# Kernel optimization log

Hardware: AMD Instinct MI355X
Metric: run time of the kernel (lower is better)

The kernel has to match this reference:

```python
import jax
import jax.numpy as jnp
from jax import lax

D_MODEL = 1024
BATCH = 4
SEQ = 8192
DEPTH = 2

GRID_W = 64
CTX_LEN = 256
N_MIXERS = 2
N_ATTN_LAYERS = (DEPTH + N_MIXERS - 1) // N_MIXERS
N_RWKV_LAYERS = DEPTH // N_MIXERS
N_MOD = 6
NORM_EPS = 1e-6

N_HEADS = 16
N_KV_HEADS = 4
HEAD_DIM = D_MODEL // N_HEADS
Q_DIM = N_HEADS * HEAD_DIM
KV_DIM = N_KV_HEADS * HEAD_DIM
ROPE_THETA = 10000.0
Q_BLOCK = 128

RWKV_HEAD = 64
RWKV_HEADS = D_MODEL // RWKV_HEAD
DECAY_LORA = 64
AAA_LORA = 64
GATE_LORA = 160
GN_EPS = 64e-5
N_DIRS = 2

D_FF = 2816
CONV_W = 3


def rms_norm(x):
    xf = x.astype(jnp.float32)
    return (xf * lax.rsqrt(jnp.mean(xf * xf, axis=-1, keepdims=True) + NORM_EPS)).astype(x.dtype)


def modulate(x, shift, scale):
    return rms_norm(x) * (1.0 + scale) + shift


def centred_shift(x):
    xp = jnp.pad(x, ((0, 0), (1, 1), (0, 0)))
    return 0.5 * (xp[:, :-2] + xp[:, 2:])


def centred_dwconv(x, w, b):
    t = x.shape[1]
    p = CONV_W // 2
    xp = jnp.pad(x, ((0, 0), (p, p), (0, 0)))
    return sum(w[j] * xp[:, j:j + t] for j in range(CONV_W)) + b


def axial_rope_tables(n_tokens):
    rows = n_tokens // GRID_W
    row = jnp.repeat(jnp.arange(rows, dtype=jnp.float32), GRID_W)
    col = jnp.tile(jnp.arange(GRID_W, dtype=jnp.float32), rows)
    n_freq = HEAD_DIM // 4
    inv_freq = ROPE_THETA ** (-jnp.arange(n_freq, dtype=jnp.float32) / n_freq)
    ang = jnp.concatenate([row[:, None] * inv_freq, col[:, None] * inv_freq], axis=-1)
    return jnp.cos(ang), jnp.sin(ang)


def apply_rope(x, cos, sin):
    xp = x.reshape(*x.shape[:-1], HEAD_DIM // 2, 2)
    x0, x1 = xp[..., 0], xp[..., 1]
    c = cos[None, :, None, :].astype(x.dtype)
    s = sin[None, :, None, :].astype(x.dtype)
    return jnp.stack([x0 * c - x1 * s, x0 * s + x1 * c], axis=-1).reshape(x.shape)


def gqa_attend(q, k, v):
    s = jnp.einsum('bqhgd,bkhd->bhgqk', q, k).astype(jnp.float32) * (HEAD_DIM ** -0.5)
    p = jax.nn.softmax(s, axis=-1).astype(v.dtype)
    return jnp.einsum('bhgqk,bkhd->bqhgd', p, v)


def attention_mixer(h_lat, h_ctx, w_qkv, q_gain, k_gain, w_o, cos, sin, need_ctx_out):
    n_group = N_HEADS // N_KV_HEADS

    def project(h):
        b, t, _ = h.shape
        q, k, v = jnp.split(h @ w_qkv, [Q_DIM, Q_DIM + KV_DIM], axis=-1)
        q = rms_norm(q.reshape(b, t, N_HEADS, HEAD_DIM)) * q_gain
        k = rms_norm(k.reshape(b, t, N_KV_HEADS, HEAD_DIM)) * k_gain
        return q, k, v.reshape(b, t, N_KV_HEADS, HEAD_DIM)

    q_l, k_l, v_l = project(h_lat)
    q_c, k_c, v_c = project(h_ctx)
    q_l = apply_rope(q_l, cos, sin)
    k_l = apply_rope(k_l, cos, sin)
    k_all = jnp.concatenate([k_c, k_l], axis=1)
    v_all = jnp.concatenate([v_c, v_l], axis=1)

    b, s, _ = h_lat.shape
    n_blk = s // Q_BLOCK
    q_blk = jnp.moveaxis(q_l.reshape(b, n_blk, Q_BLOCK, N_KV_HEADS, n_group, HEAD_DIM), 1, 0)
    o_l = lax.map(lambda qb: gqa_attend(qb, k_all, v_all), q_blk)
    o_l = jnp.moveaxis(o_l, 0, 1).reshape(b, s, Q_DIM) @ w_o

    o_c = None
    if need_ctx_out:
        c_len = h_ctx.shape[1]
        o_c = gqa_attend(q_c.reshape(b, c_len, N_KV_HEADS, n_group, HEAD_DIM), k_c, v_c)
        o_c = o_c.reshape(b, c_len, Q_DIM) @ w_o
    return o_l, o_c


def rwkv_heads(t):
    return t.reshape(t.shape[0], t.shape[1], RWKV_HEADS, RWKV_HEAD)


def l2_normalize(x):
    xf = x.astype(jnp.float32)
    return (xf / jnp.maximum(jnp.sqrt(jnp.sum(xf * xf, axis=-1, keepdims=True)), 1e-12)).astype(x.dtype)


def wkv7_scan(state0, decay, k, v, a, b, r, reverse):
    emit = r is not None
    seq = (decay, k, v, a, b) + ((r,) if emit else ())
    xs = tuple(jnp.moveaxis(t, 1, 0) for t in seq)

    def step(S, inp):
        d_t, k_t, v_t, a_t, b_t = inp[:5]
        sa = jnp.einsum('bhvk,bhk->bhv', S, a_t)
        S = S * d_t[:, :, None, :] + sa[..., None] * b_t[:, :, None, :] + v_t[..., None] * k_t[:, :, None, :]
        y = jnp.einsum('bhvk,bhk->bhv', S, inp[5]) if emit else None
        return S, y

    S, ys = lax.scan(step, state0, xs, reverse=reverse)
    return S, (jnp.moveaxis(ys, 0, 1) if emit else None)


def rwkv7_mixer(h_lat, h_ctx, mu, w_r, w_k, w_v, w_o, decay_w0, decay_w1, decay_w2,
                aaa_a0, aaa_a1, aaa_a2, gate_g1, gate_g2, k_k, k_a, r_k, gn_w, gn_b, need_ctx_out):
    def scan_inputs(h):
        xx = centred_shift(h) - h
        xw, xk, xv, xa = (h + xx * mu[i] for i in (1, 2, 3, 4))
        k = xk @ w_k
        v = rwkv_heads(xv @ w_v)
        kk = l2_normalize(rwkv_heads(k * k_k))
        dirs = []
        for d in range(N_DIRS):
            w_log = -jax.nn.softplus(-(decay_w0[d] + jnp.tanh(xw @ decay_w1[d]) @ decay_w2[d])) - 0.5
            a = jax.nn.sigmoid(aaa_a0[d] + (xa @ aaa_a1[d]) @ aaa_a2[d])
            decay = rwkv_heads(jnp.exp(-jnp.exp(w_log)))
            k_d = rwkv_heads(k * (1.0 + (a - 1.0) * k_a))
            dirs.append((decay, k_d, -kk, kk * rwkv_heads(a)))
        return xx, v, dirs

    def receptance(h, xx):
        return rwkv_heads((h + xx * mu[0]) @ w_r)

    def readout(h, xx, r, v, dirs, y):
        b, t, _ = h.shape
        mean = jnp.mean(y, axis=-1, keepdims=True)
        var = jnp.mean(jnp.square(y - mean), axis=-1, keepdims=True)
        y_n = ((y - mean) * lax.rsqrt(var + GN_EPS)).reshape(b, t, D_MODEL).astype(h.dtype) * gn_w + gn_b
        bonus = sum(jnp.sum(r * k_d * r_k, axis=-1, keepdims=True) for (_, k_d, _, _) in dirs) * v
        g = jax.nn.sigmoid((h + xx * mu[5]) @ gate_g1) @ gate_g2
        return ((y_n + bonus.reshape(b, t, D_MODEL)) * g) @ w_o

    b = h_lat.shape[0]
    xx_c, v_c, dirs_c = scan_inputs(h_ctx)
    xx_l, v_l, dirs_l = scan_inputs(h_lat)
    r_c = receptance(h_ctx, xx_c) if need_ctx_out else None
    r_l = receptance(h_lat, xx_l)
    state0 = jnp.zeros((b, RWKV_HEADS, RWKV_HEAD, RWKV_HEAD), jnp.float32)
    ys_l, ys_c = [], []
    for d in range(N_DIRS):
        reverse = d == 1
        dec_c, kd_c, a_c, b_c = dirs_c[d]
        s_ctx, y_c = wkv7_scan(state0, dec_c, kd_c, v_c, a_c, b_c, r_c, reverse)
        dec_l, kd_l, a_l, b_l = dirs_l[d]
        _, y_l = wkv7_scan(s_ctx, dec_l, kd_l, v_l, a_l, b_l, r_l, reverse)
        ys_l.append(y_l)
        ys_c.append(y_c)
    o_l = readout(h_lat, xx_l, r_l, v_l, dirs_l, sum(ys_l))
    o_c = readout(h_ctx, xx_c, r_c, v_c, dirs_c, sum(ys_c)) if need_ctx_out else None
    return o_l, o_c


def conv_ffn(h, w_up, conv_w, conv_b, w_down):
    u = centred_dwconv(h @ w_up, conv_w, conv_b)
    gate, val = jnp.split(u, 2, axis=-1)
    return (jax.nn.silu(gate) * val) @ w_down


def setup_inputs(seed: int = 0) -> dict:
    key = jax.random.key(seed)
    ks = iter(jax.random.split(key, 40))
    D = D_MODEL

    def nrm(shape, scale):
        return jax.random.normal(next(ks), shape, jnp.float32) * scale

    def gain(shape):
        return 1.0 + nrm(shape, 0.05)

    return {
        'x': nrm((BATCH, SEQ, D), 1.0),
        'c': nrm((BATCH, D), 1.0),
        'ctx': nrm((BATCH, CTX_LEN, D), 1.0),
        'c_ctx': nrm((D,), 1.0),
        'ada_w': nrm((DEPTH, D, N_MOD * D), 0.5 * D ** -0.5),
        'ada_b': nrm((DEPTH, N_MOD * D), 0.02),
        'attn_w_qkv': nrm((N_ATTN_LAYERS, D, Q_DIM + 2 * KV_DIM), D ** -0.5),
        'attn_q_gain': gain((N_ATTN_LAYERS, HEAD_DIM)),
        'attn_k_gain': gain((N_ATTN_LAYERS, HEAD_DIM)),
        'attn_w_o': nrm((N_ATTN_LAYERS, Q_DIM, D), Q_DIM ** -0.5),
        'rwkv_mu': jax.random.uniform(next(ks), (N_RWKV_LAYERS, 6, D), jnp.float32),
        'rwkv_w_r': nrm((N_RWKV_LAYERS, D, D), D ** -0.5),
        'rwkv_w_k': nrm((N_RWKV_LAYERS, D, D), D ** -0.5),
        'rwkv_w_v': nrm((N_RWKV_LAYERS, D, D), D ** -0.5),
        'rwkv_w_o': nrm((N_RWKV_LAYERS, D, D), D ** -0.5),
        'rwkv_decay_w0': jax.random.uniform(next(ks), (N_RWKV_LAYERS, N_DIRS, D), jnp.float32, minval=-7.0, maxval=-2.0),
        'rwkv_decay_w1': nrm((N_RWKV_LAYERS, N_DIRS, D, DECAY_LORA), D ** -0.5),
        'rwkv_decay_w2': nrm((N_RWKV_LAYERS, N_DIRS, DECAY_LORA, D), 0.1 * DECAY_LORA ** -0.5),
        'rwkv_aaa_a0': nrm((N_RWKV_LAYERS, N_DIRS, D), 0.1),
        'rwkv_aaa_a1': nrm((N_RWKV_LAYERS, N_DIRS, D, AAA_LORA), D ** -0.5),
        'rwkv_aaa_a2': nrm((N_RWKV_LAYERS, N_DIRS, AAA_LORA, D), 0.1 * AAA_LORA ** -0.5),
        'rwkv_gate_g1': nrm((N_RWKV_LAYERS, D, GATE_LORA), D ** -0.5),
        'rwkv_gate_g2': nrm((N_RWKV_LAYERS, GATE_LORA, D), GATE_LORA ** -0.5),
        'rwkv_k_k': 0.85 + nrm((N_RWKV_LAYERS, D), 0.05),
        'rwkv_k_a': gain((N_RWKV_LAYERS, D)),
        'rwkv_r_k': nrm((N_RWKV_LAYERS, RWKV_HEADS, RWKV_HEAD), 0.1),
        'rwkv_gn_w': gain((N_RWKV_LAYERS, D)),
        'rwkv_gn_b': nrm((N_RWKV_LAYERS, D), 0.02),
        'ffn_w_up': nrm((DEPTH, D, 2 * D_FF), D ** -0.5),
        'ffn_conv_w': nrm((DEPTH, CONV_W, 2 * D_FF), CONV_W ** -0.5),
        'ffn_conv_b': nrm((DEPTH, 2 * D_FF), 0.02),
        'ffn_w_down': nrm((DEPTH, D_FF, D), D_FF ** -0.5),
        'final_gain': gain((D,)),
    }


def reference(x, c, ctx, c_ctx, ada_w, ada_b, attn_w_qkv, attn_q_gain, attn_k_gain, attn_w_o,
              rwkv_mu, rwkv_w_r, rwkv_w_k, rwkv_w_v, rwkv_w_o, rwkv_decay_w0, rwkv_decay_w1, rwkv_decay_w2,
              rwkv_aaa_a0, rwkv_aaa_a1, rwkv_aaa_a2, rwkv_gate_g1, rwkv_gate_g2, rwkv_k_k, rwkv_k_a, rwkv_r_k,
              rwkv_gn_w, rwkv_gn_b, ffn_w_up, ffn_conv_w, ffn_conv_b, ffn_w_down, final_gain):
    cos, sin = axial_rope_tables(x.shape[1])
    x_lat, x_ctx = x, ctx
    for i in range(DEPTH):
        ctx_out = i < DEPTH - 1
        j = i // N_MIXERS
        mod_l = (jax.nn.silu(c) @ ada_w[i] + ada_b[i])[:, None, :]
        mod_c = (jax.nn.silu(c_ctx) @ ada_w[i] + ada_b[i])[None, None, :]
        sh1_l, sc1_l, g1_l, sh2_l, sc2_l, g2_l = jnp.split(mod_l, N_MOD, axis=-1)
        sh1_c, sc1_c, g1_c, sh2_c, sc2_c, g2_c = jnp.split(mod_c, N_MOD, axis=-1)
        h_l = modulate(x_lat, sh1_l, sc1_l)
        h_c = modulate(x_ctx, sh1_c, sc1_c)
        if i % N_MIXERS == 0:
            y_l, y_c = attention_mixer(h_l, h_c, attn_w_qkv[j], attn_q_gain[j], attn_k_gain[j], attn_w_o[j],
# ... rest of the reference not shown
```

## Files before the change

kernel.hip:

```cpp
#include <hip/hip_runtime.h>
#include <hip/hip_cooperative_groups.h>
#include <cstdio>
#include <cstdint>
namespace cg = cooperative_groups;

typedef unsigned short u16;
typedef _Float16 f16;
using bf16x8 = __attribute__((ext_vector_type(8))) short;
using f32x16 = __attribute__((ext_vector_type(16))) float;
using f32x4 = __attribute__((ext_vector_type(4))) float;
using u32x4 = __attribute__((ext_vector_type(4))) unsigned;
#define DI __device__ __forceinline__
DI u32x4 mk4(unsigned a, unsigned b, unsigned c, unsigned d) { u32x4 r; r[0] = a; r[1] = b; r[2] = c; r[3] = d; return r; }

constexpr int TL = 32768;
constexpr int TCX = 1024;
constexpr int MR = 33792;
constexpr int DM = 1024;
constexpr int DFF = 2816;
constexpr int NKEY = 8448;
constexpr int NPHASE = 18;
#define XB_CU(j)    (4096 + (j))
#define XB_N0       8192
#define XB_N1       8256
// ... 147 lines not shown
DI void acc_to_lds(float* Cs, const f32x4 (&acc)[4][4]) {
  __syncthreads();
  epi_direct(acc, [&](int r, int c, float v) { CS(r, c) = v; });
  __syncthreads();
}

struct TJob { const float* src; int srcK, srcN; u16* dst; int ld, koff; const float* mu; int Kpad, Npad; };
DI TJob get_job(const Params& p, int j) {
  TJob t; t.mu = nullptr; t.koff = 0;
  auto set = [&](const float* s, int K, int N, u16* d, int ld) { t.src = s; t.srcK = K; t.srcN = N; t.dst = d; t.ld = ld; t.Kpad = K; t.Npad = N; };
  switch (j) {
    case 4: set(p.w_qkv, 1024, 1536, p.qkv_t, 1024); break;
    case 5: set(p.w_o, 1024, 1024, p.wo_t, 1024); break;
    case 0: set(p.f_up, 1024, 5632, p.up_t, 1024); break;
    case 1: set(p.f_up + (size_t)1024 * 5632, 1024, 5632, p.up_t + (size_t)5632 * 1024, 1024); break;
    case 2: set(p.f_down, 2816, 1024, p.down_t, 2816); break;
    case 3: set(p.f_down + (size_t)2816 * 1024, 2816, 1024, p.down_t + (size_t)1024 * 2816, 2816); break;
    case 6: set(p.rw_r, 1024, 1024, p.rr_t, 2048); break;
    case 7: set(p.rw_r, 1024, 1024, p.rr_t, 2048); t.mu = p.mu + 0 * 1024; t.koff = 1024; break;
    case 8: set(p.rw_k, 1024, 1024, p.rk_t, 2048); break;
    case 9: set(p.rw_k, 1024, 1024, p.rk_t, 2048); t.mu = p.mu + 2 * 1024; t.koff = 1024; break;
    case 10: set(p.rw_v, 1024, 1024, p.rv_t, 2048); break;
    case 11: set(p.rw_v, 1024, 1024, p.rv_t, 2048); t.mu = p.mu + 3 * 1024; t.koff = 1024; break;
    case 12: set(p.rw_o, 1024, 1024, p.ro_t, 1024); break;
    case 13: set(p.dw1, 1024, 64, p.w1_t, 2048); break;
    case 14: set(p.dw1, 1024, 64, p.w1_t, 2048); t.mu = p.mu + 1 * 1024; t.koff = 1024; break;
    case 15: set(p.dw1 + 1024 * 64, 1024, 64, p.w1_t + 64 * 2048, 2048); break;
    case 16: set(p.dw1 + 1024 * 64, 1024, 64, p.w1_t + 64 * 2048, 2048); t.mu = p.mu + 1 * 1024; t.koff = 1024; break;
    case 17: set(p.a1, 1024, 64, p.a1_t, 2048); break;
    case 18: set(p.a1, 1024, 64, p.a1_t, 2048); t.mu = p.mu + 4 * 1024; t.koff = 1024; break;
    case 19: set(p.a1 + 1024 * 64, 1024, 64, p.a1_t + 64 * 2048, 2048); break;
    case 20: set(p.a1 + 1024 * 64, 1024, 64, p.a1_t + 64 * 2048, 2048); t.mu = p.mu + 4 * 1024; t.koff = 1024; break;
    case 21: set(p.g1, 1024, 160, p.g1_t, 2048); t.Npad = 256; break;
    case 22: set(p.g1, 1024, 160, p.g1_t, 2048); t.Npad = 256; t.mu = p.mu + 5 * 1024; t.koff = 1024; break;
    case 23: set(p.dw2, 64, 1024, p.w2_t, 64); break;
    case 24: set(p.dw2 + 64 * 1024, 64, 1024, p.w2_t + 1024 * 64, 64); break;
    case 25: set(p.a2, 64, 1024, p.a2_t, 64); break;
    case 26: set(p.a2 + 64 * 1024, 64, 1024, p.a2_t + 1024 * 64, 64); break;
    default: set(p.g2, 160, 1024, p.g2_t, 192); t.Kpad = 192; break;
  }
  return t;
}
constexpr int NJOBS = 28;
DI int job_tiles(const TJob& t) { return ((t.Kpad + 63) >> 6) * ((t.Npad + 63) >> 6); }

DI void phase_prep(const Params& p, char* smem) {
  const int tid = threadIdx.x;
  const int ttiles = 7024;
  const int n_mod = 2 * 24 * 8;
  const int n_rope = 1024;
  const int total = ttiles + n_mod + n_rope;
  float* tile = (float*)smem;
  if (blockIdx.x == 0) for (int e = tid; e < 4096; e += 256) p.zero[e] = 0;
  {
    auto decode = [&](int item, TJob& t, int& kt, int& nt) {
      int rem = item, j = 0;
      t = get_job(p, 0);
      while (true) { int n = job_tiles(t); if (rem < n) break; rem -= n; ++j; t = get_job(p, j); }
      const int ntn = (t.Npad + 63) >> 6;
      kt = rem / ntn; nt = rem % ntn;
    };
    auto load_tile = [&](const TJob& t, int kt, int nt, float (&v)[16]) {
#pragma unroll
      for (int i = 0; i < 16; ++i) {
        const int kl = i * 4 + (tid >> 6), nl = tid & 63;
        const int k = kt * 64 + kl, n = nt * 64 + nl;
        float x = 0.f;
        if (k < t.srcK && n < t.srcN) { x = t.src[(size_t)k * t.srcN + n]; if (t.mu) x *= t.mu[k]; }
        v[i] = x;
      }
    };
    TJob tc, tn; int ktc = 0, ntc = 0, ktn = 0, ntn_ = 0;
    float vc[16], vn[16];
    int item = blockIdx.x;
    if (item < ttiles) { decode(item, tc, ktc, ntc); load_tile(tc, ktc, ntc, vc); }
    for (; item < ttiles; item += gridDim.x) {
      const int nxt = item + gridDim.x;
      if (nxt < ttiles) { decode(nxt, tn, ktn, ntn_); load_tile(tn, ktn, ntn_, vn); }
      __syncthreads();
#pragma unroll
      for (int i = 0; i < 16; ++i) tile[(i * 4 + (tid >> 6)) * 65 + (tid & 63)] = vc[i];
      __syncthreads();
#pragma unroll
      for (int i = 0; i < 16; ++i) {
        const int nl = i * 4 + (tid >> 6), kl = tid & 63;
        const int k = ktc * 64 + kl, n = ntc * 64 + nl;
        if (k < tc.Kpad && n < tc.Npad) tc.dst[(size_t)n * tc.ld + tc.koff + k] = f2bf(tile[kl * 65 + nl]);
      }
      if (nxt < ttiles) {
        tc = tn; ktc = ktn; ntc = ntn_;
#pragma unroll
        for (int i = 0; i < 16; ++i) vc[i] = vn[i];
      }
    }
  }
  int first_other = ttiles + (int)blockIdx.x;
  for (int item = first_other; item < total; item += gridDim.x) {
    if (false) {
    } else if (item < ttiles + n_mod) {
      const int it = item - ttiles;
      const int layer = it / 192, cc = (it % 192) / 8, kc = it % 8;
      float* sil = (float*)smem;
      __syncthreads();
      for (int e = tid; e < 640; e += 256) {
        const int j = e >> 7, k = kc * 128 + (e & 127);
        const float v = j < 4 ? p.c[j * 1024 + k] : p.c_ctx[k];
        sil[e] = v / (1.f + __expf(-v));
      }
      __syncthreads();
      const int col = cc * 256 + tid;
      float a0 = 0, a1 = 0, a2 = 0, a3 = 0, a4 = 0;
      const float* w = p.ada_w + ((size_t)layer * 1024 + kc * 128) * 6144 + col;
#pragma unroll 16
      for (int k = 0; k < 128; ++k) {
        const float wv = w[(size_t)k * 6144];
        a0 += sil[k] * wv; a1 += sil[128 + k] * wv; a2 += sil[256 + k] * wv; a3 += sil[384 + k] * wv; a4 += sil[512 + k] * wv;
      }
      float* mp = p.modpart + ((size_t)(layer * 8 + kc) * 5) * 6144 + col;
      mp[0] = a0; mp[6144] = a1; mp[2 * 6144] = a2; mp[3 * 6144] = a3; mp[4 * 6144] = a4;
    } else {
      const int e = (item - ttiles - n_mod) * 256 + tid;
      const int s = e >> 5, pr = e & 31;
      const int f = pr & 15;
      const float inv_freq = powf(10000.f, -(float)f / 16.f);
      const float pos = (pr < 16) ? (float)(s >> 6) : (float)(s & 63);
      const float ang = pos * inv_freq;
      float sn, cs;
      sincosf(ang, &sn, &cs);
      p.rope[e * 2] = cs; p.rope[e * 2 + 1] = sn;
    }
  }
}

DI void phase_modreduce(const Params& p) {
  const int n = 2 * 5 * 6144;
  for (int e = blockIdx.x * 256 + threadIdx.x; e < n; e += gridDim.x * 256) {
    const int layer = e / (5 * 6144), r = e % (5 * 6144), col = r % 6144;
    float s = p.ada_b[layer * 6144 + col];
    for (int kc = 0; kc < 8; ++kc) s += p.modpart[(size_t)(layer * 8 + kc) * 5 * 6144 + r];
    p.modv[e] = s;
  }
}

template <bool FROM_INPUT>
DI void phase_modulate(const Params& p, int layer, int which, int nrows) {
  const int lane = threadIdx.x & 63;
  const int gw = blockIdx.x * 4 + (threadIdx.x >> 6), nw = gridDim.x * 4;
  auto load_row = [&](int row, float4 (&v)[4]) {
    const float* src = FROM_INPUT ? xin_ptr(p, row) : resid_ptr(p, row);
#pragma unroll
    for (int i = 0; i < 4; ++i) v[i] = *(const float4*)(src + i * 256 + lane * 4);
  };
  float4 v[4], vn[4];
  int row = gw;
  if (row < nrows) load_row(row, v);
  for (; row < nrows; row += nw) {
    const int nxt = row + nw;
    if (nxt < nrows) load_row(nxt, vn);
    const float* mv = p.modv + ((size_t)layer * 5 + midx_of(row)) * 6144 + which * 3072;
    float ss = 0.f;
#pragma unroll
    for (int i = 0; i < 4; ++i) ss += v[i].x * v[i].x + v[i].y * v[i].y + v[i].z * v[i].z + v[i].w * v[i].w;
    ss = wave_sum(ss);
    const float rinv = rsqrtf(ss * (1.f / 1024.f) + 1e-6f);
#pragma unroll
    for (int i = 0; i < 4; ++i) {
      const int col = i * 256 + lane * 4;
      const float4 sh = *(const float4*)(mv + col);
      const float4 sc = *(const float4*)(mv + 1024 + col);
      uint2 o;
      o.x = pack2(v[i].x * rinv * (1.f + sc.x) + sh.x, v[i].y * rinv * (1.f + sc.y) + sh.y);
      o.y = pack2(v[i].z * rinv * (1.f + sc.z) + sh.z, v[i].w * rinv * (1.f + sc.w) + sh.w);
      *(uint2*)(p.H + (size_t)row * DM + col) = o;
    }
#pragma unroll
    for (int i = 0; i < 4; ++i) v[i] = vn[i];
  }
}

DI void modrow(const Params& p, int row, bool valid, int lane, float (&h)[16]) {
  if (!valid) {
#pragma unroll
    for (int i = 0; i < 16; ++i) h[i] = 0.f;
    return;
  }
  const float* src = resid_ptr(p, row);
  const float* mv = p.modv + ((size_t)1 * 5 + midx_of(row)) * 6144;
  float ss = 0.f;
#pragma unroll
  for (int i = 0; i < 4; ++i) {
    const float4 v = *(const float4*)(src + i * 256 + lane * 4);
    h[i * 4 + 0] = v.x; h[i * 4 + 1] = v.y; h[i * 4 + 2] = v.z; h[i * 4 + 3] = v.w;
    ss += v.x * v.x + v.y * v.y + v.z * v.z + v.w * v.w;
  }
  ss = wave_sum(ss);
  const float rinv = rsqrtf(ss * (1.f / 1024.f) + 1e-6f);
#pragma unroll
  for (int i = 0; i < 4; ++i) {
    const int col = i * 256 + lane * 4;
    const float4 sh = *(const float4*)(mv + col);
    const float4 sc = *(const float4*)(mv + 1024 + col);
    h[i * 4 + 0] = h[i * 4 + 0] * rinv * (1.f + sc.x) + sh.x;
    h[i * 4 + 1] = h[i * 4 + 1] * rinv * (1.f + sc.y) + sh.y;
    h[i * 4 + 2] = h[i * 4 + 2] * rinv * (1.f + sc.z) + sh.z;
    h[i * 4 + 3] = h[i * 4 + 3] * rinv * (1.f + sc.w) + sh.w;
  }
}
DI void phase_rwkv_shift(const Params& p) {
  const int lane = threadIdx.x & 63;
  const int gw = blockIdx.x * 4 + (threadIdx.x >> 6), nw = gridDim.x * 4;
  const int nitems = MR / 8;
  for (int item = gw; item < nitems; item += nw) {
    const int r0 = item * 8;
    int sb, T;
    if (r0 < TL) { sb = r0 & ~8191; T = 8192; } else { sb = TL + ((r0 - TL) & ~255); T = 256; }
    float hm[16], hc[16], hn[16];
    modrow(p, r0 - 1, r0 - 1 >= sb, lane, hm);
    modrow(p, r0, true, lane, hc);
    for (int j = 0; j < 8; ++j) {
      const int row = r0 + j;
      modrow(p, row + 1, row + 1 < sb + T, lane, hn);
#pragma unroll
      for (int i = 0; i < 4; ++i) {
        const int col = i * 256 + lane * 4;
        float xx[4];
#pragma unroll
        for (int e = 0; e < 4; ++e) xx[e] = 0.5f * (hm[i * 4 + e] + hn[i * 4 + e]) - hc[i * 4 + e];
        uint2 o, o2;
        o.x = pack2(hc[i * 4 + 0], hc[i * 4 + 1]); o.y = pack2(hc[i * 4 + 2], hc[i * 4 + 3]);
        o2.x = pack2(xx[0], xx[1]); o2.y = pack2(xx[2], xx[3]);
        *(uint2*)(p.H + (size_t)row * DM + col) = o;
        *(uint2*)(p.XX + (size_t)row * DM + col) = o2;
      }
#pragma unroll
      for (int i = 0; i < 16; ++i) { hm[i] = hc[i]; hc[i] = hn[i]; }
    }
  }
}

DI void phase_qkv(const Params& p, char* smem) {
  float* Cs = (float*)smem;
  const int tid = threadIdx.x;
  int g0, gend, gstep; work_range(264 * 12, g0, gend, gstep);
  for (int tile = g0; tile < gend; tile += gstep) {
    int mt, nt; band_decode(tile, 264, 12, mt, nt);
    const int m0 = mt * 128;
    f32x4 acc[4][4];
    gemm_mainloop(smem, 1, 1024,
                  [&](int r, int) { return (const u16*)(p.H + (size_t)(m0 + r) * DM); },
                  [&](int c) { return (const u16*)(p.qkv_t + (size_t)(nt * 128 + c) * 1024); }, acc);
    acc_to_lds(Cs, acc);
    const bool isctx = m0 >= TL;
    const int b = isctx ? (m0 - TL) >> 8 : m0 >> 13;
    const int t0 = isctx ? (m0 - TL) & 255 : m0 & 8191;
    if (nt < 10) {
      const int lane = tid & 63, wave = tid >> 6;
      const int hh = lane >> 5, pr = lane & 31;
      const bool isq = nt < 8;
      const float* gain = isq ? p.q_gain : p.k_gain;
      const float qs = isq ? 0.125f * 1.4426950408889634f : 1.f;
      const float g0 = gain[2 * pr] * qs, g1 = gain[2 * pr + 1] * qs;
      u16* dstb;
      size_t tstride = 64;
      if (isq) {
        const int head = nt * 2 + hh;
        dstb = isctx ? p.QC + ((size_t)(b * 16 + head) * 256 + t0) * 64 : p.Q + ((size_t)(b * 16 + head) * 8192 + t0) * 64;
      } else {
        const int kh = (nt - 8) * 2 + hh;
        dstb = p.Kb + ((size_t)(b * 4 + kh) * NKEY + (isctx ? t0 : 256 + t0)) * 64;
      }
#pragma unroll 4
      for (int rr = 0; rr < 32; ++rr) {
        const int r = wave * 32 + rr;
        const float2 v = *(const float2*)&CS(r, 2 * lane);
        float ss = v.x * v.x + v.y * v.y;
        ss = sum32(ss);
        const float rinv = rsqrtf(ss * (1.f / 64.f) + 1e-6f);
        float x0 = v.x * rinv * g0, x1 = v.y * rinv * g1;
        if (!isctx) {
          const float2 cssn = *(const float2*)(p.rope + ((size_t)(t0 + r) * 32 + pr) * 2);
          const float y0 = x0 * cssn.x - x1 * cssn.y, y1 = x0 * cssn.y + x1 * cssn.x;
          x0 = y0; x1 = y1;
        }
        *(unsigned*)(dstb + (size_t)r * tstride + 2 * pr) = pack2(x0, x1);
      }
    } else {
      const int keybase = (isctx ? t0 : 256 + t0);
      for (int j = 0; j < 4; ++j) {
        const int item = tid + 256 * j;
        const int d = item & 63, hh = (item >> 6) & 1, rg = item >> 7;
        const int kh = (nt - 10) * 2 + hh;
        float v[16];
#pragma unroll
        for (int i = 0; i < 16; ++i) v[i] = CS(rg * 16 + i, hh * 64 + d);
        u16* dst = p.Vt + ((size_t)(b * 4 + kh) * 64 + d) * NKEY + keybase + rg * 16;
        *(u32x4*)(dst) = mk4(pack2(v[0], v[1]), pack2(v[2], v[3]), pack2(v[8], v[9]), pack2(v[10], v[11]));
        *(u32x4*)(dst + 8) = mk4(pack2(v[4], v[5]), pack2(v[6], v[7]), pack2(v[12], v[13]), pack2(v[14], v[15]));
      }
    }
  }
}

DI void phase_attn(const Params& p, char* smem) {
  u16* Ks = (u16*)smem;
  u16* Vs = Ks + 64 * 64;
  const int tid = threadIdx.x, lane = tid & 63, wave = tid >> 6;
  const int sw = (lane >> 1) & 7, hsel = lane >> 5;
  float mq = 0.f, mk = 0.f;
  for (int d = 0; d < 64; ++d) { mq = fmaxf(mq, fabsf(p.q_gain[d])); mk = fmaxf(mk, fabsf(p.k_gain[d])); }
  const float c0 = 0.125f * 1.4426950408889634f * 64.f * mq * mk * 1.02f + 0.5f;
  f32x16 negc;
#pragma unroll
  for (int i = 0; i < 16; ++i) negc[i] = -c0;
  int ga, gae, gs, gc, gce, gs2;
  work_range(4096, ga, gae, gs);
  work_range(128, gc, gce, gs2);
  const int n_lat = ga < gae ? (gae - ga + gs - 1) / gs : 0;
  const int n_ctx = gc < gce ? (gce - gc + gs2 - 1) / gs2 : 0;
  for (int wi = 0; wi < n_lat + n_ctx; ++wi) {
    const int item = wi < n_lat ? ga + wi * gs : 4096 + gc + (wi - n_lat) * gs2;
    int b, kvh, qb, nkt;
    const u16* qbase;
    size_t orow;
    const int head_g = wave;
    if (item < 4096) {
      b = item >> 10; kvh = (item >> 8) & 3; qb = item & 255; nkt = NKEY / 64;
      qbase = p.Q + ((size_t)(b * 16 + kvh * 4 + head_g) * 8192 + qb * 32) * 64;
      orow = (size_t)b * 8192 + qb * 32;
    } else {
      const int j = item - 4096;
      b = j >> 5; kvh = (j >> 3) & 3; qb = j & 7; nkt = 4;
      qbase = p.QC + ((size_t)(b * 16 + kvh * 4 + head_g) * 256 + qb * 32) * 64;
      orow = (size_t)TL + b * 256 + qb * 32;
    }
    const int head = kvh * 4 + head_g;
    bf16x8 qf[4];
#pragma unroll
    for (int ks = 0; ks < 4; ++ks) qf[ks] = *(const bf16x8*)(qbase + (lane & 31) * 64 + ks * 16 + hsel * 8);
    const u16* kg = p.Kb + (size_t)(b * 4 + kvh) * NKEY * 64;
    const u16* vg = p.Vt + (size_t)(b * 4 + kvh) * 64 * NKEY;
    f32x16 oacc[2];
#pragma unroll
    for (int i = 0; i < 16; ++i) { oacc[0][i] = 0.f; oacc[1][i] = 0.f; }
    f32x2 ls2 = {0.f, 0.f};
    u32x4 rk[2], rv[2];
#pragma unroll
    for (int q = 0; q < 2; ++q) {
      const int ch = tid + 256 * q;
      rk[q] = *(const u32x4*)(kg + (size_t)ch * 8);
      rv[q] = *(const u32x4*)(vg + (size_t)(ch >> 3) * NKEY + (ch & 7) * 8);
    }
    for (int kt = 0; kt < nkt; ++kt) {
      __syncthreads();
#pragma unroll
      for (int q = 0; q < 2; ++q) {
        const int ch = tid + 256 * q;
        const int row = ch >> 3, cc = ch & 7;
        const int pc = cc ^ ((row >> 1) & 7);
        *(u32x4*)(Ks + row * 64 + pc * 8) = rk[q];
        *(u32x4*)(Vs + row * 64 + pc * 8) = rv[q];
      }
      __syncthreads();
      if (kt + 1 < nkt) {
#pragma unroll
        for (int q = 0; q < 2; ++q) {
          const int ch = tid + 256 * q;
          rk[q] = *(const u32x4*)(kg + (size_t)(kt + 1) * 4096 + (size_t)ch * 8);
          rv[q] = *(const u32x4*)(vg + (size_t)(ch >> 3) * NKEY + (kt + 1) * 64 + (ch & 7) * 8);
        }
      }
      f32x16 sacc[2];
      bf16x8 kf[2][4];
#pragma unroll
      for (int kb = 0; kb < 2; ++kb)
#pragma unroll
        for (int ks = 0; ks < 4; ++ks) kf[kb][ks] = *(const bf16x8*)(Ks + (kb * 32 + (lane & 31)) * 64 + (((ks * 2 + hsel) ^ sw) * 8));
      __builtin_amdgcn_sched_barrier(0);
#pragma unroll
      for (int kb = 0; kb < 2; ++kb)
#pragma unroll
        for (int ks = 0; ks < 4; ++ks)
          sacc[kb] = __builtin_amdgcn_mfma_f32_32x32x16_bf16(kf[kb][ks], qf[ks], ks == 0 ? negc : sacc[kb], 0, 0, 0);
      bf16x8 vf[4][2];
#pragma unroll
      for (int c4 = 0; c4 < 4; ++c4)
#pragma unroll
        for (int db = 0; db < 2; ++db) vf[c4][db] = *(const bf16x8*)(Vs + (db * 32 + (lane & 31)) * 64 + (((2 * c4 + hsel) ^ sw) * 8));
#pragma unroll
      for (int kb = 0; kb < 2; ++kb)
#pragma unroll
        for (int i = 0; i < 16; i += 2) {
          const float e0 = __builtin_amdgcn_exp2f(sacc[kb][i]), e1 = __builtin_amdgcn_exp2f(sacc[kb][i + 1]);
          sacc[kb][i] = e0; sacc[kb][i + 1] = e1;
          const f32x2 e2 = {e0, e1};
          ls2 += e2;
        }
#pragma unroll
      for (int kb = 0; kb < 2; ++kb)
#pragma unroll
        for (int s2 = 0; s2 < 2; ++s2) {
          unsigned w[4];
#pragma unroll
          for (int e = 0; e < 4; ++e) w[e] = pack2(sacc[kb][8 * s2 + 2 * e], sacc[kb][8 * s2 + 2 * e + 1]);
          u32x4 pw = mk4(w[0], w[1], w[2], w[3]);
          const bf16x8 pf = __builtin_bit_cast(bf16x8, pw);
#pragma unroll
          for (int db = 0; db < 2; ++db) oacc[db] = __builtin_amdgcn_mfma_f32_32x32x16_bf16(vf[2 * kb + s2][db], pf, oacc[db], 0, 0, 0);
        }
    }
    const float lsum = ls2[0] + ls2[1];
    const float l = lsum + __shfl_xor(lsum, 32, 64);
    const float inv = 1.f / l;
    u16* od = p.H + (orow + (lane & 31)) * DM + head * 64;
#pragma unroll
    for (int db = 0; db < 2; ++db)
#pragma unroll
      for (int g = 0; g < 4; ++g) {
        uint2 o;
        o.x = pack2(oacc[db][g * 4 + 0] * inv, oacc[db][g * 4 + 1] * inv);
        o.y = pack2(oacc[db][g * 4 + 2] * inv, oacc[db][g * 4 + 3] * inv);
        *(uint2*)(od + db * 32 + 8 * g + 4 * hsel) = o;
      }
  }
}

template <bool FROM_INPUT>
DI void phase_proj_res(const Params& p, char* smem, const u16* A, int lda, int K, const u16* Bt, int layer, int gate_idx, int mtiles) {
  int g0, gend, gstep; work_range(mtiles * 8, g0, gend, gstep);
  for (int tile = g0; tile < gend; tile += gstep) {
    int mt, nt; band_decode(tile, mtiles, 8, mt, nt);
    const int m0 = mt * 128;
    f32x4 acc[4][4];
    gemm_mainloop(smem, 1, K,
                  [&](int r, int) { return A + (size_t)(m0 + r) * lda; },
                  [&](int c) { return Bt + (size_t)(nt * 128 + c) * K; }, acc);
    const float* gate = p.modv + ((size_t)layer * 5 + midx_of(m0)) * 6144 + gate_idx * 1024 + nt * 128;
    const float* sb = (FROM_INPUT ? xin_ptr(p, m0) : (const float*)resid_ptr(p, m0)) + nt * 128;
    float* db = resid_ptr(p, m0) + nt * 128;
    epi_direct(acc, [&](int r, int c, float v) { db[r * DM + c] = sb[r * DM + c] + gate[c] * v; });
  }
}

DI void phase_ffn_up(const Params& p, char* smem, int layer, bool with_ctx, u16* ACT) {
  float* Cs = (float*)smem;
  const int tid = threadIdx.x;
  const int mtiles = with_ctx ? 276 : 264;
  int g0, gend, gstep; work_range(mtiles * 44, g0, gend, gstep);
  const u16* up = p.up_t + (size_t)layer * 5632 * 1024;
  const float* cw = p.f_cw + (size_t)layer * 3 * 5632;
  const float* cb = p.f_cb + (size_t)layer * 5632;
  for (int tile = g0; tile < gend; tile += gstep) {
    int mt, nt; band_decode(tile, mtiles, 44, mt, nt);
    int rowbase, T, j;
    if (mt < 264) { rowbase = (mt / 66) * 8192; T = 8192; j = mt % 66; }
    else { const int m2 = mt - 264; rowbase = TL + (m2 / 3) * 256; T = 256; j = m2 % 3; }
    const int tb = j * 126 - 1;
    f32x4 acc[4][4];
    gemm_mainloop(smem, 1, 1024,
                  [&](int r, int) { const int t = tb + r; return (t >= 0 && t < T) ? (const u16*)(p.H + (size_t)(rowbase + t) * DM) : (const u16*)p.zero; },
                  [&](int c) { return up + (size_t)(c < 64 ? nt * 64 + c : 2816 + nt * 64 + (c - 64)) * 1024; }, acc);
    acc_to_lds(Cs, acc);
    const int c = tid & 63, rq = tid >> 6;
    const int n = nt * 64 + c;
    const float g0 = cw[n], g1 = cw[5632 + n], g2 = cw[2 * 5632 + n], gb = cb[n];
    const float v0 = cw[2816 + n], v1 = cw[5632 + 2816 + n], v2 = cw[2 * 5632 + 2816 + n], vb = cb[2816 + n];
    const int rs = 1 + rq * 32;
    int re = rs + 32; if (re > 127) re = 127;
    float gp = CS(rs - 1, c), gc = CS(rs, c), vp = CS(rs - 1, c + 64), vc = CS(rs, c + 64);
    for (int r = rs; r < re; ++r) {
      const float gn = CS(r + 1, c), vn = CS(r + 1, c + 64);
      const int t = tb + r;
      if (t < T) {
        const float g = g0 * gp + g1 * gc + g2 * gn + gb;
        const float v = v0 * vp + v1 * vc + v2 * vn + vb;
        const float a = g * __builtin_amdgcn_rcpf(1.f + __expf(-g)) * v;
        ACT[(size_t)(rowbase + t) * DFF + n] = f2bf(a);
      }
      gp = gc; gc = gn; vp = vc; vc = vn;
    }
  }
}

DI void phase_rwkv_gemms(const Params& p, char* smem) {
  float* Cs = (float*)smem;
  const int tid = threadIdx.x;
  int g0, gend, gstep; work_range(7312, g0, gend, gstep);
  for (int tile = g0; tile < gend; tile += gstep) {
    int job, mt, nt;
    const u16* Bt;
    if (tile < 2048) { job = 0; band_decode(tile, 256, 8, mt, nt); Bt = p.rr_t; }
    else if (tile < 4160) { job = 1; band_decode(tile - 2048, 264, 8, mt, nt); Bt = p.rk_t; }
    else if (tile < 6272) { job = 2; band_decode(tile - 4160, 264, 8, mt, nt); Bt = p.rv_t; }
    else if (tile < 6536) { job = 3; mt = tile - 6272; nt = 0; Bt = p.w1_t; }
    else if (tile < 6800) { job = 4; mt = tile - 6536; nt = 0; Bt = p.a1_t; }
    else { job = 5; band_decode(tile - 6800, 256, 2, mt, nt); Bt = p.g1_t; }
    const int m0 = mt * 128;
    f32x4 acc[4][4];
    gemm_mainloop(smem, 2, 1024,
                  [&](int r, int part) { return (const u16*)((part ? p.XX : p.H) + (size_t)(m0 + r) * DM); },
                  [&](int c) { return Bt + (size_t)(nt * 128 + c) * 2048; }, acc);
    if (job == 0) {
      epi_direct(acc, [&](int r, int c, float v) { p.R16[(size_t)(m0 + r) * DM + nt * 128 + c] = (f16)v; });
    } else if (job == 2) {
      epi_direct(acc, [&](int r, int c, float v) { p.V16[(size_t)(m0 + r) * DM + nt * 128 + c] = (f16)v; });
    } else if (job == 3) {
      epi_direct(acc, [&](int r, int c, float v) { p.LW[(size_t)(m0 + r) * 128 + c] = f2bf(tanhf(v)); });
    } else if (job == 4) {
      epi_direct(acc, [&](int r, int c, float v) { p.LA[(size_t)(m0 + r) * 128 + c] = f2bf(v); });
    } else if (job == 5) {
      epi_direct(acc, [&](int r, int c, float v) {
        const int col = nt * 128 + c;
        if (col < 192) p.LG[(size_t)(m0 + r) * 192 + col] = col < 160 ? f2bf(sigmoid_fast(v)) : (u16)0;
      });
    } else {
      acc_to_lds(Cs, acc);
      const int lane = tid & 63, wave = tid >> 6;
      const int col = nt * 128 + 2 * lane;
      const float kk0 = p.k_k[col], kk1 = p.k_k[col + 1];
#pragma unroll 4
      for (int rr = 0; rr < 32; ++rr) {
        const int r = wave * 32 + rr;
        const float2 v = *(const float2*)&CS(r, 2 * lane);
        const float a0 = v.x * kk0, a1 = v.y * kk1;
        float ss = a0 * a0 + a1 * a1;
        ss = sum32(ss);
        const float inv = 1.f / fmaxf(sqrtf(ss), 1e-12f);
        f16 k2[2], n2[2];
        k2[0] = (f16)v.x; k2[1] = (f16)v.y; n2[0] = (f16)(a0 * inv); n2[1] = (f16)(a1 * inv);
        *(unsigned*)(p.K16 + (size_t)(m0 + r) * DM + col) = *(const unsigned*)k2;
        *(unsigned*)(p.KK16 + (size_t)(m0 + r) * DM + col) = *(const unsigned*)n2;
      }
    }
  }
}

#define XB_TMO      128
#define XB_XCNT(j)  (256  + 64 * (j))
#define XB_XSUB(j)  (1280 + 64 * (j))
#define XB_XGEN(j)  (2304 + 64 * (j))
#define XB_TOP      3328
#define XB_TOPGEN   3392
#define XB_SPIN_CAP (1u << 20)
DI unsigned xb_ld(unsigned* p) { return __hip_atomic_load(p, __ATOMIC_RELAXED, __HIP_MEMORY_SCOPE_AGENT); }
DI unsigned xb_add(unsigned* p, unsigned v) { return __hip_atomic_fetch_add(p, v, __ATOMIC_RELAXED, __HIP_MEMORY_SCOPE_AGENT); }
DI unsigned xb_xcc_id() { return (unsigned)__builtin_amdgcn_s_getreg((3 << 11) | 20) & 0xFu; }
#define XB_SPIN(cond, bar) do { unsigned _sp = 0; while (cond) { __builtin_amdgcn_s_sleep(1); \
    if ((++_sp & 255u) == 0u) { if (xb_ld(&(bar)[XB_TMO])) break; if (_sp > XB_SPIN_CAP) { atomicAdd(&(bar)[XB_TMO], 1u); break; } } } } while (0)
struct XbState { unsigned x, nloc, nx; };
DI void xb_census(unsigned* bar, unsigned x, unsigned& nloc, unsigned& nx) {
  const unsigned G = gridDim.x;
  unsigned sum, cnt, mine, sp = 0u;
  for (;;) {
    sum = 0u; cnt = 0u; mine = 0u;
#pragma unroll
    for (unsigned j = 0; j < 16; ++j) { const unsigned c = xb_ld(&bar[XB_XCNT(j)]); sum += c; cnt += (c > 0u) ? 1u : 0u; mine = (j == x) ? c : mine; }
    if (sum == G) break;
    __builtin_amdgcn_s_sleep(1);
    if ((++sp & 255u) == 0u) { if (xb_ld(&bar[XB_TMO])) break; if (sp > XB_SPIN_CAP) { atomicAdd(&bar[XB_TMO], 1u); break; } }
  }
  nloc = mine > 0u ? mine : 1u; nx = cnt > 0u ? cnt : 1u;
}
DI void grid_barrier(unsigned* bar, XbState& st) {
  asm volatile("s_waitcnt vmcnt(0)" ::: "memory");
  __syncthreads();
  if (threadIdx.x == 0) {
    __builtin_amdgcn_s_waitcnt(0);
    if (st.nloc == 0u) xb_census(bar, st.x, st.nloc, st.nx);
    const unsigned nloc = st.nloc, nx = st.nx;
    const unsigned old = xb_add(&bar[XB_XSUB(st.x)], 1u);
    const unsigned gen = old / nloc;
    if (old + 1u == (gen + 1u) * nloc) {
      __builtin_amdgcn_fence(__ATOMIC_RELEASE, "agent");
      asm volatile("s_waitcnt vmcnt(0)" ::: "memory");
      const unsigned og = xb_add(&bar[XB_TOP], 1u);
      const unsigned tg = og / nx;
      if (og + 1u == (tg + 1u) * nx) xb_add(&bar[XB_TOPGEN], 1u);
      else XB_SPIN(xb_ld(&bar[XB_TOPGEN]) == tg, bar);
      __builtin_amdgcn_fence(__ATOMIC_ACQUIRE, "agent");
      xb_add(&bar[XB_XGEN(st.x)], 1u);
      asm volatile("s_waitcnt vmcnt(0)" ::: "memory");
    } else {
      XB_SPIN(xb_ld(&bar[XB_XGEN(st.x)]) == gen, bar);
      __builtin_amdgcn_fence(__ATOMIC_ACQUIRE, "agent");
      asm volatile("s_waitcnt vmcnt(0)" ::: "memory");
    }
  }
  __syncthreads();
}

struct ScanLds {
  float dec[2][16][64], kd[2][16][64], nk[2][16][64], bb[2][16][64], rr[2][16][64];
  float vv[2][16][16];
  float yy[2][16][16];
  float bp[2][4][16];
};

template <int DIR, bool EMIT>
DI void scan_steps(const ScanLds& L, int bsel, int c0, int myrow, int l15, f32x2& Sa, f32x2& Sb, float& ykeep) {
  f32x4 d4[2], k4[2], n4[2], b4[2], r4[2];
  float vv[2];
  auto ld = [&](int slot, int s) {
    d4[slot] = *(const f32x4*)&L.dec[bsel][s][c0];
    k4[slot] = *(const f32x4*)&L.kd[bsel][s][c0];
    n4[slot] = *(const f32x4*)&L.nk[bsel][s][c0];
    b4[slot] = *(const f32x4*)&L.bb[bsel][s][c0];
    if (EMIT) r4[slot] = *(const f32x4*)&L.rr[bsel][s][c0];
    vv[slot] = L.vv[bsel][s][myrow];
  };
  ld(0, DIR ? 15 : 0);
#pragma unroll
  for (int ss = 0; ss < 16; ++ss) {
    const int s = DIR ? 15 - ss : ss;
    const int cur = ss & 1;
    if (ss + 1 < 16) ld(cur ^ 1, DIR ? 14 - ss : ss + 1);
    const f32x2 nlo = {n4[cur][0], n4[cur][1]}, nhi = {n4[cur][2], n4[cur][3]};
    const f32x2 dlo = {d4[cur][0], d4[cur][1]}, dhi = {d4[cur][2], d4[cur][3]};
    const f32x2 klo = {k4[cur][0], k4[cur][1]}, khi = {k4[cur][2], k4[cur][3]};
    const f32x2 blo = {b4[cur][0], b4[cur][1]}, bhi = {b4[cur][2], b4[cur][3]};
    f32x2 t = Sa * nlo + Sb * nhi;
    float sa = dpp_sum16(t[0] + t[1]);
    const f32x2 sa2 = {sa, sa}, v2 = {vv[cur], vv[cur]};
    Sa = Sa * dlo + (sa2 * blo + v2 * klo);
    Sb = Sb * dhi + (sa2 * bhi + v2 * khi);
    if (EMIT) {
      const f32x2 rlo = {r4[cur][0], r4[cur][1]}, rhi = {r4[cur][2], r4[cur][3]};
      const f32x2 u = Sa * rlo + Sb * rhi;
      const float y = dpp_sum16(u[0] + u[1]);
      ykeep = (l15 == s) ? y : ykeep;
    }
  }
}

template <int DIR>
DI void scan_item(const Params& p, ScanLds& L, int b, int h, int q) {
  constexpr int dir = DIR;
  const int tid = threadIdx.x, lane = tid & 63, wave = tid >> 6;
  const int l15 = lane & 15, l4 = lane >> 4;
  const int colw = h * 64 + wave * 16 + l15;
  const int chd = wave * 16 + l15;
  bf16x8 w2f[2], a2f[2];
#pragma unroll
  for (int ks = 0; ks < 2; ++ks) {
    w2f[ks] = *(const bf16x8*)(p.w2_t + ((size_t)(dir * 1024 + colw) * 64 + ks * 32 + l4 * 8));
    a2f[ks] = *(const bf16x8*)(p.a2_t + ((size_t)(dir * 1024 + colw) * 64 + ks * 32 + l4 * 8));
  }
  const float w0c = p.dw0[dir * 1024 + colw], a0c = p.a0[dir * 1024 + colw], kac = p.k_a[colw], rkc = p.r_k[colw];
  f32x2 Sa = {0.f, 0.f}, Sb = {0.f, 0.f};
  const int myrow = wave * 4 + l4;
  const int c0 = l15 * 4;
  bf16x8 lwf[2], laf[2];
  f16 kv[4], kkv[4], rv[4];
  f16 vvr;
  auto chunk_rowbase = [&](int c, bool& isctx) -> int {
    if (c < 16) { isctx = true; const int cc = dir ? 15 - c : c; return TL + b * 256 + cc * 16; }
    isctx = false; const int cc = dir ? 511 - (c - 16) : (c - 16); return b * 8192 + cc * 16;
  };
  auto stage_load = [&](int c) {
    bool isctx; const int rb = chunk_rowbase(c, isctx);
#pragma unroll
    for (int ks = 0; ks < 2; ++ks) {
      lwf[ks] = *(const bf16x8*)(p.LW + ((size_t)(rb + l15) * 128 + dir * 64 + ks * 32 + l4 * 8));
      laf[ks] = *(const bf16x8*)(p.LA + ((size_t)(rb + l15) * 128 + dir * 64 + ks * 32 + l4 * 8));
    }
#pragma unroll
    for (int i = 0; i < 4; ++i) {
      const size_t off = (size_t)(rb + l4 * 4 + i) * DM + colw;
      kv[i] = p.K16[off]; kkv[i] = p.KK16[off];
      rv[i] = isctx ? (f16)0.f : p.R16[off];
    }
    vvr = p.V16[(size_t)(rb + (tid >> 4)) * DM + h * 64 + q * 16 + (tid & 15)];
  };
  auto stage_compute = [&](int c) {
    const int bsel = c & 1;
    f32x4 wacc = {0.f, 0.f, 0.f, 0.f}, aacc = {0.f, 0.f, 0.f, 0.f};
    wacc = __builtin_amdgcn_mfma_f32_16x16x32_bf16(lwf[0], w2f[0], wacc, 0, 0, 0);
    wacc = __builtin_amdgcn_mfma_f32_16x16x32_bf16(lwf[1], w2f[1], wacc, 0, 0, 0);
    aacc = __builtin_amdgcn_mfma_f32_16x16x32_bf16(laf[0], a2f[0], aacc, 0, 0, 0);
    aacc = __builtin_amdgcn_mfma_f32_16x16x32_bf16(laf[1], a2f[1], aacc, 0, 0, 0);
    float bpart[4];
#pragma unroll
    for (int i = 0; i < 4; ++i) {
      const int s = l4 * 4 + i;
      const float sg = sigmoid_fast(w0c + wacc[i]);
      const float dec = __expf(-0.6065306597126334f * sg);
      const float a = sigmoid_fast(a0c + aacc[i]);
      const float k = (float)kv[i], kk = (float)kkv[i], r = (float)rv[i];
      const float kd = k * (1.f + (a - 1.f) * kac);
      L.dec[bsel][s][chd] = dec;
      L.kd[bsel][s][chd] = kd;
      L.nk[bsel][s][chd] = -kk;
      L.bb[bsel][s][chd] = kk * a;
      L.rr[bsel][s][chd] = r;
      if (q == 0) bpart[i] = dpp_sum16(r * kd * rkc);
    }
    if (q == 0 && l15 == 0) {
#pragma unroll
      for (int i = 0; i < 4; ++i) L.bp[bsel][wave][l4 * 4 + i] = bpart[i];
    }
    L.vv[bsel][tid >> 4][tid & 15] = (float)vvr;
  };
  auto write_bonus = [&](int c) {
    if (q == 0 && tid < 16) {
      bool isctx; const int rb = chunk_rowbase(c, isctx);
      const int b2 = c & 1;
      p.bonus[((size_t)dir * MR + rb + tid) * 16 + h] = L.bp[b2][0][tid] + L.bp[b2][1][tid] + L.bp[b2][2][tid] + L.bp[b2][3][tid];
    }
  };
  __syncthreads();
  stage_load(0);
  stage_compute(0);
  __syncthreads();
  write_bonus(0);
  const int NCH = 528;
  float ykeep = 0.f;
#pragma unroll 1
  for (int c = 0; c < 16; ++c) {
    stage_load(c + 1);
    scan_steps<DIR, false>(L, c & 1, c0, myrow, l15, Sa, Sb, ykeep);
    stage_compute(c + 1);
    __syncthreads();
    write_bonus(c + 1);
  }
#pragma unroll 1
  for (int c = 16; c < NCH; ++c) {
    const int bsel = c & 1;
// ... 392 lines not shown
```

Measured before the change: 6.667 ms.

## Double query tile per wave and stream K/V via async global-to-LDS double buffering

Each attention work item now covers 64 queries per head instead of 32, so every K/V tile staged in LDS feeds two query sub-blocks and global K/V traffic per query is halved. The register-staged K/V copy is replaced with direct global_load_lds into a double buffer, prefetching the next tile while the current one is computed, leaving one barrier per iteration instead of two. The cost is doubled accumulator and exponent state, which raises register pressure and may lower occupancy. With half as many work items there is also a risk of uneven load balance across CUs.

Measured after the change: 6.551 ms. Within noise of the previous version (-1.7%).

```diff
diff --git a/kernel.hip b/kernel.hip
--- a/kernel.hip
+++ b/kernel.hip
@@ -473,8 +473,6 @@
 }
 
 DI void phase_attn(const Params& p, char* smem) {
-  u16* Ks = (u16*)smem;
-  u16* Vs = Ks + 64 * 64;
   const int tid = threadIdx.x, lane = tid & 63, wave = tid >> 6;
   const int sw = (lane >> 1) & 7, hsel = lane >> 5;
   float mq = 0.f, mk = 0.f;
@@ -484,114 +482,119 @@
 #pragma unroll
   for (int i = 0; i < 16; ++i) negc[i] = -c0;
   int ga, gae, gs, gc, gce, gs2;
-  work_range(4096, ga, gae, gs);
-  work_range(128, gc, gce, gs2);
+  work_range(2048, ga, gae, gs);
+  work_range(64, gc, gce, gs2);
   const int n_lat = ga < gae ? (gae - ga + gs - 1) / gs : 0;
   const int n_ctx = gc < gce ? (gce - gc + gs2 - 1) / gs2 : 0;
   for (int wi = 0; wi < n_lat + n_ctx; ++wi) {
-    const int item = wi < n_lat ? ga + wi * gs : 4096 + gc + (wi - n_lat) * gs2;
+    const int item = wi < n_lat ? ga + wi * gs : 2048 + gc + (wi - n_lat) * gs2;
     int b, kvh, qb, nkt;
     const u16* qbase;
     size_t orow;
     const int head_g = wave;
-    if (item < 4096) {
-      b = item >> 10; kvh = (item >> 8) & 3; qb = item & 255; nkt = NKEY / 64;
-      qbase = p.Q + ((size_t)(b * 16 + kvh * 4 + head_g) * 8192 + qb * 32) * 64;
-      orow = (size_t)b * 8192 + qb * 32;
+    if (item < 2048) {
+      b = item >> 9; kvh = (item >> 7) & 3; qb = item & 127; nkt = NKEY / 64;
+      qbase = p.Q + ((size_t)(b * 16 + kvh * 4 + head_g) * 8192 + qb * 64) * 64;
+      orow = (size_t)b * 8192 + qb * 64;
     } else {
-      const int j = item - 4096;
-      b = j >> 5; kvh = (j >> 3) & 3; qb = j & 7; nkt = 4;
-      qbase = p.QC + ((size_t)(b * 16 + kvh * 4 + head_g) * 256 + qb * 32) * 64;
-      orow = (size_t)TL + b * 256 + qb * 32;
+      const int j = item - 2048;
+      b = j >> 4; kvh = (j >> 2) & 3; qb = j & 3; nkt = 4;
+      qbase = p.QC + ((size_t)(b * 16 + kvh * 4 + head_g) * 256 + qb * 64) * 64;
+      orow = (size_t)TL + b * 256 + qb * 64;
     }
     const int head = kvh * 4 + head_g;
-    bf16x8 qf[4];
-#pragma unroll
-    for (int ks = 0; ks < 4; ++ks) qf[ks] = *(const bf16x8*)(qbase + (lane & 31) * 64 + ks * 16 + hsel * 8);
+    bf16x8 qf[2][4];
+#pragma unroll
+    for (int qi = 0; qi < 2; ++qi)
+#pragma unroll
+      for (int ks = 0; ks < 4; ++ks) qf[qi][ks] = *(const bf16x8*)(qbase + (qi * 32 + (lane & 31)) * 64 + ks * 16 + hsel * 8);
     const u16* kg = p.Kb + (size_t)(b * 4 + kvh) * NKEY * 64;
     const u16* vg = p.Vt + (size_t)(b * 4 + kvh) * 64 * NKEY;
-    f32x16 oacc[2];
-#pragma unroll
-    for (int i = 0; i < 16; ++i) { oacc[0][i] = 0.f; oacc[1][i] = 0.f; }
-    f32x2 ls2 = {0.f, 0.f};
-    u32x4 rk[2], rv[2];
-#pragma unroll
-    for (int q = 0; q < 2; ++q) {
-      const int ch = tid + 256 * q;
-      rk[q] = *(const u32x4*)(kg + (size_t)ch * 8);
-      rv[q] = *(const u32x4*)(vg + (size_t)(ch >> 3) * NKEY + (ch & 7) * 8);
-    }
+    f32x16 oacc[2][2];
+#pragma unroll
+    for (int i = 0; i < 16; ++i) { oacc[0][0][i] = 0.f; oacc[0][1][i] = 0.f; oacc[1][0][i] = 0.f; oacc[1][1][i] = 0.f; }
+    f32x2 ls2[2] = {{0.f, 0.f}, {0.f, 0.f}};
+    const int grow = wave * 8 + (lane >> 3);
+    const int gsrc = ((lane & 7) ^ ((grow >> 1) & 7)) * 8;
+    const u16* kgl = kg + (size_t)grow * 64 + gsrc;
+    const u16* vgl = vg + (size_t)grow * NKEY + gsrc;
+    char* const wb = smem + wave * 1024;
+    auto stage_kv = [&](int kt, int buf) {
+#pragma unroll
+      for (int q = 0; q < 2; ++q) {
+        __builtin_amdgcn_global_load_lds((const unsigned*)(kgl + (size_t)kt * 4096 + q * 32 * 64), (unsigned*)(wb + buf * 16384 + q * 4096), 16, 0, 0);
+        __builtin_amdgcn_global_load_lds((const unsigned*)(vgl + (size_t)q * 32 * NKEY + kt * 64), (unsigned*)(wb + buf * 16384 + 8192 + q * 4096), 16, 0, 0);
+      }
+    };
+    __syncthreads();
+    stage_kv(0, 0);
+    asm volatile("s_waitcnt vmcnt(0)" ::: "memory");
+    __syncthreads();
     for (int kt = 0; kt < nkt; ++kt) {
+      const int buf = kt & 1;
+      if (kt + 1 < nkt) stage_kv(kt + 1, buf ^ 1);
+      const u16* Ks = (const u16*)(smem + buf * 16384);
+      const u16* Vs = Ks + 64 * 64;
+      f32x16 sacc[2][2];
+#pragma unroll
+      for (int kb = 0; kb < 2; ++kb) {
+        bf16x8 kf[4];
+#pragma unroll
+        for (int ks = 0; ks < 4; ++ks) kf[ks] = *(const bf16x8*)(Ks + (kb * 32 + (lane & 31)) * 64 + (((ks * 2 + hsel) ^ sw) * 8));
+#pragma unroll
+        for (int ks = 0; ks < 4; ++ks) {
+          sacc[0][kb] = __builtin_amdgcn_mfma_f32_32x32x16_bf16(kf[ks], qf[0][ks], ks == 0 ? negc : sacc[0][kb], 0, 0, 0);
+          sacc[1][kb] = __builtin_amdgcn_mfma_f32_32x32x16_bf16(kf[ks], qf[1][ks], ks == 0 ? negc : sacc[1][kb], 0, 0, 0);
+        }
+      }
+#pragma unroll
+      for (int qi = 0; qi < 2; ++qi)
+#pragma unroll
+        for (int kb = 0; kb < 2; ++kb)
+#pragma unroll
+          for (int i = 0; i < 16; i += 2) {
+            const float e0 = __builtin_amdgcn_exp2f(sacc[qi][kb][i]), e1 = __builtin_amdgcn_exp2f(sacc[qi][kb][i + 1]);
+            sacc[qi][kb][i] = e0; sacc[qi][kb][i + 1] = e1;
+            const f32x2 e2 = {e0, e1};
+            ls2[qi] += e2;
+          }
+#pragma unroll
+      for (int kb = 0; kb < 2; ++kb)
+#pragma unroll
+        for (int s2 = 0; s2 < 2; ++s2) {
+          bf16x8 vfr[2];
+#pragma unroll
+          for (int db = 0; db < 2; ++db) vfr[db] = *(const bf16x8*)(Vs + (db * 32 + (lane & 31)) * 64 + (((2 * (2 * kb + s2) + hsel) ^ sw) * 8));
+#pragma unroll
+          for (int qi = 0; qi < 2; ++qi) {
+            unsigned w[4];
+#pragma unroll
+            for (int e = 0; e < 4; ++e) w[e] = pack2(sacc[qi][kb][8 * s2 + 2 * e], sacc[qi][kb][8 * s2 + 2 * e + 1]);
+            u32x4 pw = mk4(w[0], w[1], w[2], w[3]);
+            const bf16x8 pf = __builtin_bit_cast(bf16x8, pw);
+#pragma unroll
+            for (int db = 0; db < 2; ++db) oacc[qi][db] = __builtin_amdgcn_mfma_f32_32x32x16_bf16(vfr[db], pf, oacc[qi][db], 0, 0, 0);
+          }
+        }
+      asm volatile("s_waitcnt vmcnt(0)" ::: "memory");
       __syncthreads();
-#pragma unroll
-      for (int q = 0; q < 2; ++q) {
-        const int ch = tid + 256 * q;
-        const int row = ch >> 3, cc = ch & 7;
-        const int pc = cc ^ ((row >> 1) & 7);
-        *(u32x4*)(Ks + row * 64 + pc * 8) = rk[q];
-        *(u32x4*)(Vs + row * 64 + pc * 8) = rv[q];
-      }
-      __syncthreads();
-      if (kt + 1 < nkt) {
-#pragma unroll
-        for (int q = 0; q < 2; ++q) {
-          const int ch = tid + 256 * q;
-          rk[q] = *(const u32x4*)(kg + (size_t)(kt + 1) * 4096 + (size_t)ch * 8);
-          rv[q] = *(const u32x4*)(vg + (size_t)(ch >> 3) * NKEY + (kt + 1) * 64 + (ch & 7) * 8);
+    }
+#pragma unroll
+    for (int qi = 0; qi < 2; ++qi) {
+      const float lsum = ls2[qi][0] + ls2[qi][1];
+      const float l = lsum + __shfl_xor(lsum, 32, 64);
+      const float inv = 1.f / l;
+      u16* od = p.H + (orow + qi * 32 + (lane & 31)) * DM + head * 64;
+#pragma unroll
+      for (int db = 0; db < 2; ++db)
+#pragma unroll
+        for (int g = 0; g < 4; ++g) {
+          uint2 o;
+          o.x = pack2(oacc[qi][db][g * 4 + 0] * inv, oacc[qi][db][g * 4 + 1] * inv);
+          o.y = pack2(oacc[qi][db][g * 4 + 2] * inv, oacc[qi][db][g * 4 + 3] * inv);
+          *(uint2*)(od + db * 32 + 8 * g + 4 * hsel) = o;
         }
-      }
-      f32x16 sacc[2];
-      bf16x8 kf[2][4];
-#pragma unroll
-      for (int kb = 0; kb < 2; ++kb)
-#pragma unroll
-        for (int ks = 0; ks < 4; ++ks) kf[kb][ks] = *(const bf16x8*)(Ks + (kb * 32 + (lane & 31)) * 64 + (((ks * 2 + hsel) ^ sw) * 8));
-      __builtin_amdgcn_sched_barrier(0);
-#pragma unroll
-      for (int kb = 0; kb < 2; ++kb)
-#pragma unroll
-        for (int ks = 0; ks < 4; ++ks)
-          sacc[kb] = __builtin_amdgcn_mfma_f32_32x32x16_bf16(kf[kb][ks], qf[ks], ks == 0 ? negc : sacc[kb], 0, 0, 0);
-      bf16x8 vf[4][2];
-#pragma unroll
-      for (int c4 = 0; c4 < 4; ++c4)
-#pragma unroll
-        for (int db = 0; db < 2; ++db) vf[c4][db] = *(const bf16x8*)(Vs + (db * 32 + (lane & 31)) * 64 + (((2 * c4 + hsel) ^ sw) * 8));
-#pragma unroll
-      for (int kb = 0; kb < 2; ++kb)
-#pragma unroll
-        for (int i = 0; i < 16; i += 2) {
-          const float e0 = __builtin_amdgcn_exp2f(sacc[kb][i]), e1 = __builtin_amdgcn_exp2f(sacc[kb][i + 1]);
-          sacc[kb][i] = e0; sacc[kb][i + 1] = e1;
-          const f32x2 e2 = {e0, e1};
-          ls2 += e2;
-        }
-#pragma unroll
-      for (int kb = 0; kb < 2; ++kb)
-#pragma unroll
-        for (int s2 = 0; s2 < 2; ++s2) {
-          unsigned w[4];
-#pragma unroll
-          for (int e = 0; e < 4; ++e) w[e] = pack2(sacc[kb][8 * s2 + 2 * e], sacc[kb][8 * s2 + 2 * e + 1]);
-          u32x4 pw = mk4(w[0], w[1], w[2], w[3]);
-          const bf16x8 pf = __builtin_bit_cast(bf16x8, pw);
-#pragma unroll
-          for (int db = 0; db < 2; ++db) oacc[db] = __builtin_amdgcn_mfma_f32_32x32x16_bf16(vf[2 * kb + s2][db], pf, oacc[db], 0, 0, 0);
-        }
-    }
-    const float lsum = ls2[0] + ls2[1];
-    const float l = lsum + __shfl_xor(lsum, 32, 64);
-    const float inv = 1.f / l;
-    u16* od = p.H + (orow + (lane & 31)) * DM + head * 64;
-#pragma unroll
-    for (int db = 0; db < 2; ++db)
-#pragma unroll
-      for (int g = 0; g < 4; ++g) {
-        uint2 o;
-        o.x = pack2(oacc[db][g * 4 + 0] * inv, oacc[db][g * 4 + 1] * inv);
-        o.y = pack2(oacc[db][g * 4 + 2] * inv, oacc[db][g * 4 + 3] * inv);
-        *(uint2*)(od + db * 32 + 8 * g + 4 * hsel) = o;
-      }
+    }
   }
 }
 
```
